# Kernel optimization log

Measured on AMD Instinct MI355X. Metric: run time of the kernel, lower is better.

Reference implementation:

```python
"""Hybrid decoder layer with Hymba-style parallel head groups (causal).

Per layer:
  h = x + W_out( concat[ GLA(head group A), dilated sliding-window attention(head group B) ] )
        where both groups read one RMSNorm(x) through one combined input projection
  h = h + memory cross-attention( RMSNorm(h), RMSNorm(mem) )
  h = h + gated conv-FFN( RMSNorm(h) )
after DEPTH layers: final RMSNorm.

Inputs : x (BATCH, SEQ, D_MODEL), mem (BATCH, MEM_LEN, D_MODEL), per-layer weights stacked
         on a leading DEPTH axis, one T5 relative-bias table rel_bias (REL_BUCKETS, DIL_HEADS)
         shared by all layers.
Output : (BATCH, SEQ, D_MODEL)
"""
import math, functools
import jax, jax.numpy as jnp
from jax import lax
import numpy as np

D_MODEL = 4096
BATCH = 4
SEQ = 4096
DEPTH = 1

MEM_LEN = 256
RMS_EPS = 1e-6
GLA_HEADS = 4
GLA_DV = D_MODEL // 2 // GLA_HEADS
GLA_DK = GLA_DV // 2
GLA_LOWRANK = 16
GLA_TAU = 16.0
GLA_CHUNK = 64
DIL_HEAD_DIM = 128
DIL_HEADS = D_MODEL // 2 // DIL_HEAD_DIM
DIL_CONFIGS = ((128, 1), (512, 4), (2048, 16))
REL_BUCKETS = 32
REL_MAX_DIST = 2048
XATTN_HEADS = 4
XATTN_HEAD_DIM = 128
XATTN_WIDTH = XATTN_HEADS * XATTN_HEAD_DIM
D_FF = ((8 * D_MODEL // 3 + 255) // 256) * 256
CONV_WIDTH = 3
MIX_WIDTH = GLA_HEADS * GLA_DV + DIL_HEADS * DIL_HEAD_DIM
NEG_INF = -1e30


def _proj_sizes():
    return (GLA_HEADS * GLA_DK,
            GLA_HEADS * GLA_DK,
            GLA_HEADS * GLA_DV,
            GLA_LOWRANK,
            GLA_HEADS * GLA_DV,
            DIL_HEADS * DIL_HEAD_DIM,
            DIL_HEADS * DIL_HEAD_DIM,
            DIL_HEADS * DIL_HEAD_DIM)


def rmsnorm(x, g):
    xf = x.astype(jnp.float32)
    y = xf * lax.rsqrt(jnp.mean(xf * xf, axis=-1, keepdims=True) + RMS_EPS)
    return (y * g.astype(jnp.float32)).astype(x.dtype)


def t5_bucket(dist):
    max_exact = REL_BUCKETS // 2
    d_f = jnp.maximum(dist, 1).astype(jnp.float32)
    large = max_exact + (jnp.log(d_f / max_exact) / math.log(REL_MAX_DIST / max_exact)
                         * (REL_BUCKETS - max_exact)).astype(jnp.int32)
    large = jnp.minimum(large, REL_BUCKETS - 1)
    return jnp.where(dist < max_exact, dist, large)


def gla_chunked(q, k, v, g_log):
    """Causal GLA: S_t = diag(a_t) S_{t-1} + k_t^T v_t, o_t = q_t S_t.
    q, k, g_log: (B, S, H, DK) float32 (g_log = log a_t <= 0); v: (B, S, H, DV).
    Returns (B, S, H, DV)."""
    B, S, H, DK = q.shape
    DV = v.shape[-1]
    C = GLA_CHUNK
    N = S // C

    def chunk(t):
        return t.reshape(B, N, C, H, -1).transpose(1, 0, 3, 2, 4)

    q, k, v, g = map(chunk, (q * DK ** -0.5, k, v, g_log))
    b = jnp.cumsum(g, axis=3)
    b_last = b[:, :, :, -1:, :]
    b_mid = b[:, :, :, C // 2:C // 2 + 1, :]
    q_start = q * jnp.exp(b)
    k_end = k * jnp.exp(b_last - b)
    chunk_decay = jnp.exp(b_last[:, :, :, 0, :])

    def step(state, inp):
        q_c, k_c, v_c, dec = inp
        o_c = jnp.einsum('bhcd,bhde->bhce', q_c, state)
        state = state * dec[..., None] + jnp.einsum('bhcd,bhce->bhde', k_c, v_c)
        return state, o_c

    state0 = jnp.zeros((B, H, DK, DV), jnp.float32)
    _, o_inter = lax.scan(step, state0, (q_start, k_end, v, chunk_decay))

    att = jnp.einsum('nbhcd,nbhjd->nbhcj', q * jnp.exp(b - b_mid), k * jnp.exp(b_mid - b))
    att = jnp.where(jnp.tril(jnp.ones((C, C), bool)), att, 0.0)
    o = o_inter + jnp.einsum('nbhcj,nbhje->nbhce', att, v)
    return o.transpose(1, 0, 3, 2, 4).reshape(B, S, H, DV)


def dilated_branch(q, k, v, dilation, steps, rel_bias):
    """One (window, dilation) configuration: each query attends to itself and the
    positions at distances d, 2d, ..., steps*d behind it. Keys are gathered by stride
    (reshape into residue classes mod d) and swept in banded blocks of `steps` queries.
    q, k, v: (B, S, H, E). Returns unnormalised output (B,S,H,E) f32, row max and
    softmax denominator (B,S,H) f32."""
    B, S, H, E = q.shape
    L = S // dilation
    nb = -(-L // steps)
    Lp = nb * steps

    def to_blocks(t):
        t = t.reshape(B, L, dilation, H, E)
        t = jnp.pad(t, ((0, 0), (0, Lp - L), (0, 0), (0, 0), (0, 0)))
        return t.reshape(B, nb, steps, dilation, H, E)

    def with_prev(t):
        prev = jnp.pad(t, ((0, 0), (1, 0), (0, 0), (0, 0), (0, 0), (0, 0)))[:, :-1]
        return jnp.concatenate([prev, t], axis=2)

    qb, kb, vb = to_blocks(q), to_blocks(k), to_blocks(v)
    kw, vw = with_prev(kb), with_prev(vb)
    logits = jnp.einsum('bnqrhe,bnkrhe->bnrhqk', qb, kw,
                        preferred_element_type=jnp.float32) * (E ** -0.5)

    qi = jnp.arange(steps)[:, None]
    kj = jnp.arange(2 * steps)[None, :]
    rel = qi + steps - kj
    band = (rel >= 0) & (rel <= steps)
    key_exists = (jnp.arange(nb)[:, None, None] * steps + kj[None] - steps) >= 0
    valid = band[None] & key_exists
    bias = rel_bias[t5_bucket(jnp.clip(rel, 0, steps) * dilation)].astype(jnp.float32)
    logits = logits + jnp.transpose(bias, (2, 0, 1))[None, None, None]
    logits = jnp.where(valid[None, :, None, None], logits, NEG_INF)

    m = jnp.max(logits, axis=-1)
    p = jnp.exp(logits - m[..., None])
    s = jnp.sum(p, axis=-1)
    o = jnp.einsum('bnrhqk,bnkrhe->bnqrhe', p.astype(v.dtype), vw,
                   preferred_element_type=jnp.float32)

    o = o.reshape(B, Lp, dilation, H, E)[:, :L].reshape(B, S, H, E)
    m = jnp.transpose(m, (0, 1, 4, 2, 3)).reshape(B, Lp, dilation, H)[:, :L].reshape(B, S, H)
    s = jnp.transpose(s, (0, 1, 4, 2, 3)).reshape(B, Lp, dilation, H)[:, :L].reshape(B, S, H)
    return o, m, s


def dilated_attention(q, k, v, rel_bias):
    outs = [dilated_branch(q, k, v, d, w // d, rel_bias) for (w, d) in DIL_CONFIGS]
    m_max = functools.reduce(jnp.maximum, [m for _, m, _ in outs])
    num = jnp.zeros(q.shape, jnp.float32)
    den = jnp.zeros(q.shape[:-1], jnp.float32)
    for o, m, s in outs:
        wgt = jnp.exp(m - m_max)
        num = num + wgt[..., None] * o
        den = den + wgt * s
    return num / den[..., None]


def memory_cross_attention(hn, memn, w_q, w_k, w_v, w_o):
    B, S, _ = hn.shape
    M = memn.shape[1]
    q = (hn @ w_q).reshape(B, S, XATTN_HEADS, XATTN_HEAD_DIM)
    k = (memn @ w_k).reshape(B, M, XATTN_HEADS, XATTN_HEAD_DIM)
    v = (memn @ w_v).reshape(B, M, XATTN_HEADS, XATTN_HEAD_DIM)
    logits = jnp.einsum('bshe,bmhe->bhsm', q, k,
                        preferred_element_type=jnp.float32) * (XATTN_HEAD_DIM ** -0.5)
    p = jax.nn.softmax(logits, axis=-1)
    o = jnp.einsum('bhsm,bmhe->bshe', p.astype(v.dtype), v).reshape(B, S, XATTN_WIDTH)
    return o @ w_o


def causal_dwconv(u, w, b):
    K = w.shape[0]
    S = u.shape[1]
    up = jnp.pad(u, ((0, 0), (K - 1, 0), (0, 0)))
    y = b
    for i in range(K):
        y = y + up[:, i:i + S] * w[i]
    return y


def hybrid_layer(x, mem, rel_bias, norm_mix_g, w_in, gla_w_gate2, gla_b_gate, gla_norm_g,
                 w_out, norm_xattn_g, mem_norm_g, w_xq, w_xk, w_xv, w_xo, norm_ffn_g,
                 w_ffn_gate, w_ffn_up, ffn_conv_w, ffn_conv_b, w_ffn_down):
    B, S, _ = x.shape
    f32 = jnp.float32

    hn = rmsnorm(x, norm_mix_g)
    proj = hn @ w_in
    split_at = np.cumsum(_proj_sizes())[:-1].tolist()
    gq, gk, gv, glr, gr, dq, dk, dv = jnp.split(proj, split_at, axis=-1)

    g_log = jax.nn.log_sigmoid((glr @ gla_w_gate2 + gla_b_gate).astype(f32)) / GLA_TAU
    o_gla = gla_chunked(gq.reshape(B, S, GLA_HEADS, GLA_DK).astype(f32),
                        gk.reshape(B, S, GLA_HEADS, GLA_DK).astype(f32),
                        gv.reshape(B, S, GLA_HEADS, GLA_DV).astype(f32),
                        g_log.reshape(B, S, GLA_HEADS, GLA_DK))
    o_gla = rmsnorm(o_gla, gla_norm_g) * jax.nn.silu(
        gr.astype(f32)).reshape(B, S, GLA_HEADS, GLA_DV)
    o_gla = o_gla.reshape(B, S, GLA_HEADS * GLA_DV)

    o_dil = dilated_attention(dq.reshape(B, S, DIL_HEADS, DIL_HEAD_DIM),
                              dk.reshape(B, S, DIL_HEADS, DIL_HEAD_DIM),
                              dv.reshape(B, S, DIL_HEADS, DIL_HEAD_DIM), rel_bias)
    o_dil = o_dil.reshape(B, S, DIL_HEADS * DIL_HEAD_DIM)

    mix = jnp.concatenate([o_gla, o_dil], axis=-1).astype(x.dtype) @ w_out
    h = x + mix

    h = h + memory_cross_attention(rmsnorm(h, norm_xattn_g), rmsnorm(mem, mem_norm_g),
                                   w_xq, w_xk, w_xv, w_xo)

    hn = rmsnorm(h, norm_ffn_g)
    gate = causal_dwconv(hn @ w_ffn_gate, ffn_conv_w, ffn_conv_b)
    h = h + (jax.nn.silu(gate) * (hn @ w_ffn_up)) @ w_ffn_down
    return h


def setup_inputs(seed: int = 0) -> dict:
    key = jax.random.key(seed)
    ks = jax.random.split(key, 22)
    f32 = jnp.float32

    def nrm(k, shape, scale):
        return jax.random.normal(k, shape, f32) * scale

    def gain(k, shape):
        return 1.0 + 0.05 * jax.random.normal(k, shape, f32)

    L = DEPTH
    n_cols = sum(_proj_sizes())
    return {
        'x': nrm(ks[0], (BATCH, SEQ, D_MODEL), 1.0),
        'mem': nrm(ks[1], (BATCH, MEM_LEN, D_MODEL), 1.0),
        'rel_bias': nrm(ks[2], (REL_BUCKETS, DIL_HEADS), 0.5),
        'norm_mix_g': gain(ks[3], (L, D_MODEL)),
        'w_in': nrm(ks[4], (L, D_MODEL, n_cols), D_MODEL ** -0.5),
        'gla_w_gate2': nrm(ks[5], (L, GLA_LOWRANK, GLA_HEADS * GLA_DK), GLA_LOWRANK ** -0.5),
        'gla_b_gate': nrm(ks[6], (L, GLA_HEADS * GLA_DK), 0.1),
        'gla_norm_g': gain(ks[7], (L, GLA_DV)),
        'w_out': nrm(ks[8], (L, MIX_WIDTH, D_MODEL), MIX_WIDTH ** -0.5),
        'norm_xattn_g': gain(ks[9], (L, D_MODEL)),
        'mem_norm_g': gain(ks[10], (L, D_MODEL)),
        'w_xq': nrm(ks[11], (L, D_MODEL, XATTN_WIDTH), D_MODEL ** -0.5),
        'w_xk': nrm(ks[12], (L, D_MODEL, XATTN_WIDTH), D_MODEL ** -0.5),
        'w_xv': nrm(ks[13], (L, D_MODEL, XATTN_WIDTH), D_MODEL ** -0.5),
        'w_xo': nrm(ks[14], (L, XATTN_WIDTH, D_MODEL), XATTN_WIDTH ** -0.5),
        'norm_ffn_g': gain(ks[15], (L, D_MODEL)),
        'w_ffn_gate': nrm(ks[16], (L, D_MODEL, D_FF), D_MODEL ** -0.5),
        'w_ffn_up': nrm(ks[17], (L, D_MODEL, D_FF), D_MODEL ** -0.5),
        'ffn_conv_w': nrm(ks[18], (L, CONV_WIDTH, D_FF), CONV_WIDTH ** -0.5),
        'ffn_conv_b': nrm(ks[19], (L, D_FF), 0.02),
        'w_ffn_down': nrm(ks[20], (L, D_FF, D_MODEL), D_FF ** -0.5),
        'final_norm_g': gain(ks[21], (D_MODEL,)),
    }


def reference(x, mem, rel_bias, norm_mix_g, w_in, gla_w_gate2, gla_b_gate, gla_norm_g,
              w_out, norm_xattn_g, mem_norm_g, w_xq, w_xk, w_xv, w_xo, norm_ffn_g,
              w_ffn_gate, w_ffn_up, ffn_conv_w, ffn_conv_b, w_ffn_down, final_norm_g):
    h = x
    for i in range(DEPTH):
        h = hybrid_layer(h, mem, rel_bias, norm_mix_g[i], w_in[i], gla_w_gate2[i],
                         gla_b_gate[i], gla_norm_g[i], w_out[i], norm_xattn_g[i],
                         mem_norm_g[i], w_xq[i], w_xk[i], w_xv[i], w_xo[i], norm_ffn_g[i],
                         w_ffn_gate[i], w_ffn_up[i], ffn_conv_w[i], ffn_conv_b[i],
                         w_ffn_down[i])
    return rmsnorm(h, final_norm_g)
```

## Files before the change

### kernel.hip

```cpp
#include <hip/hip_runtime.h>
#include <hip/hip_bf16.h>
#include <cstdio>
#include <cstdint>
#include <cmath>
#include <type_traits>
#ifndef MK_N_LAUNCHES
#define MK_N_LAUNCHES 1
#endif
namespace pg8 {
#define PG8_LAS __attribute__((address_space(3)))
typedef unsigned short bf16_t;
typedef short bf16x8 __attribute__((ext_vector_type(8)));
typedef float f32x4 __attribute__((ext_vector_type(4)));
typedef unsigned u32x4 __attribute__((ext_vector_type(4)));
constexpr int BM = 256, BK = 64, HALF = 128, HTB = HALF * BK * 2  , STAGE_BYTES = 8 * HTB, NXCD = 8, WGM = 8;

__host__ __device__ __forceinline__ int lds_byte(int r, int c) { const int st = (r >> 4) * 2 + (c >> 5), rr = r & 15, cc = c & 31, ob = rr * 64 + cc * 2; return st * 1024 + (ob ^ (((ob >> 9) & 1) << 5)); }
__host__ __device__ __forceinline__ void stage_rc(int b, int& R, int& C) { const int st = b / 1024, sb = b % 1024, swz = sb ^ (((sb >> 9) & 1) << 5); R = (st >> 1) * 16 + swz / 64; C = (st & 1) * 32 + (swz % 64) / 2; }
__host__ __device__ __forceinline__ int perm32(int rho) { const int n = rho >> 4, i = rho & 15; return 8 * (i >> 2) + 4 * n + (i & 3); }

struct Unit { int pm, pn; };
struct Gemm { const bf16_t* A; const bf16_t* Bt; int M, N, K; };

struct StaticOrder {
// ... 28 lines not shown
            if (colt < 1024) { base = gq; ld = 1024; c0 = colt; } else if (colt < 2048) { base = gk; ld = 1024; c0 = colt - 1024; }
            else if (colt < 4096) { base = gv; ld = 2048; c0 = colt - 2048; } else { base = gr; ld = 2048; c0 = colt - 4096; }
            const int col0 = c0 + wc * 32 + 8 * fq;
#pragma unroll
            for (int ai = 0; ai < 2; ++ai)
#pragma unroll
                for (int m = 0; m < 4; ++m) { bf16_t* rowp = base + (size_t)(row0 + ai * HALF + m * 16) * ld + col0;
#pragma unroll
                    for (int bj = 0; bj < 2; ++bj) { const f32x4 v0 = acc[ai][bj][m][0], v1 = acc[ai][bj][m][1];
                        u32x4 w; w.x = cvt_pk_bf16(v0[0], v0[1]); w.y = cvt_pk_bf16(v0[2], v0[3]); w.z = cvt_pk_bf16(v1[0], v1[1]); w.w = cvt_pk_bf16(v1[2], v1[3]);
                        __builtin_nontemporal_store(w, (u32x4*)(rowp + bj * HALF)); } }
        } else {
            const int c = colt - 6144, ten = c >> 11, h0 = (c & 2047) >> 7;
            bf16_t* base = dqkv + (size_t)ten * ((size_t)16384 * 2048) + wc * 32 + 8 * fq;
#pragma unroll
            for (int ai = 0; ai < 2; ++ai)
#pragma unroll
                for (int m = 0; m < 4; ++m) { const int row = row0 + ai * HALF + m * 16, b = row >> 12, sq = row & 4095;
#pragma unroll
                    for (int bj = 0; bj < 2; ++bj) { const f32x4 v0 = acc[ai][bj][m][0], v1 = acc[ai][bj][m][1];
                        u32x4 w; w.x = cvt_pk_bf16(v0[0], v0[1]); w.y = cvt_pk_bf16(v0[2], v0[3]); w.z = cvt_pk_bf16(v1[0], v1[1]); w.w = cvt_pk_bf16(v1[2], v1[3]);
                        __builtin_nontemporal_store(w, (u32x4*)(base + ((size_t)((b * 16 + h0 + bj) * 4096 + sq)) * 128)); } }
        }
    }
};
struct EpiScaleBf16 {
    static constexpr bool PERM = true, AFTER_DRAIN = false, PREFETCH = false, I8 = false; typedef f32x4 AccT;
    bf16_t* O; int ldc; const unsigned long long* ss; float inv_n;
    __device__ __forceinline__ void operator()(const f32x4 (&acc)[2][2][4][2], const Unit& u, int wr, int wc, int fr, int fq) const {
        const int row0 = u.pm * BM + wr * 64 + fr, col0 = u.pn * BM + wc * 32 + 8 * fq;
#pragma unroll
        for (int ai = 0; ai < 2; ++ai)
#pragma unroll
            for (int m = 0; m < 4; ++m) { const int row = row0 + ai * HALF + m * 16; const float rs = ss ? rstd_of(ss, row, inv_n) : 1.0f; bf16_t* rowp = O + (size_t)row * ldc + col0;
#pragma unroll
                for (int bj = 0; bj < 2; ++bj) { const f32x4 v0 = acc[ai][bj][m][0] * rs, v1 = acc[ai][bj][m][1] * rs;
                    u32x4 w; w.x = cvt_pk_bf16(v0[0], v0[1]); w.y = cvt_pk_bf16(v0[2], v0[3]); w.z = cvt_pk_bf16(v1[0], v1[1]); w.w = cvt_pk_bf16(v1[2], v1[3]);
                    *(u32x4*)(rowp + bj * HALF) = w; } }
    }
};
struct EpiResid {
    static constexpr bool PERM = true, AFTER_DRAIN = false, PREFETCH = false, I8 = false; typedef f32x4 AccT;
    const float* base32; const bf16_t* base16; bf16_t* hb; unsigned long long* ss; int ldc; unsigned* amax;
    __device__ __forceinline__ void operator()(const f32x4 (&acc)[2][2][4][2], const Unit& u, int wr, int wc, int fr, int fq) const {
        const int row0 = u.pm * BM + wr * 64 + fr, col0 = u.pn * BM + wc * 32 + 8 * fq;
        f32x4 bc[2][2], bn[2][2]; u32x4 hc[2], hn[2];
// ... 493 lines not shown
}
constexpr int NWAVES = 8;
#ifndef MK_N_LAUNCHES
#define MK_N_LAUNCHES 1
#endif
constexpr int NPH = 13;
constexpr int N_LAUNCHES = MK_N_LAUNCHES;
static_assert(N_LAUNCHES == 1 || N_LAUNCHES == NPH, "MK_N_LAUNCHES is 1 or 13");

#ifndef FFN_I8
#define FFN_I8 1
#endif
constexpr int NB = 4, SEQ = 4096, DM = 4096, M = NB * SEQ;
constexpr int MEMLEN = 256, MROWS = NB * MEMLEN;
constexpr int NIN = 12304, NPROJ = 12288;
constexpr int DFF = 11008, NGU = 2 * DFF;
constexpr int XW = 512;
constexpr float RMS_EPS = 1e-6f;

constexpr size_t MiB = 1u << 20;
constexpr size_t WS_CTL = 0, CTL_ZERO_BYTES = 1 * MiB;
constexpr size_t WS_BT = 1 * MiB;
constexpr size_t WS_Q0K0 = 1 * MiB + 64 * 1024;
constexpr size_t WS_WIN = 2 * MiB;
constexpr size_t WS_WLR = 98 * MiB;
constexpr size_t WS_WOUT = 99 * MiB;
constexpr size_t WS_WXQ = 131 * MiB;
constexpr size_t WS_WXKV = 135 * MiB;
constexpr size_t WS_WXO = 143 * MiB;
constexpr size_t WS_MEMN = 147 * MiB;
constexpr size_t WS_XKV = 155 * MiB;
constexpr size_t WS_WGU = 160 * MiB;
constexpr size_t WS_WDN = 332 * MiB;
constexpr size_t WS_DQKV = 160 * MiB;
constexpr size_t WS_GK = 352 * MiB;
constexpr size_t WS_GQ = 384 * MiB;
constexpr size_t WS_XN = 418 * MiB;
constexpr size_t WS_MIX = 546 * MiB;
constexpr size_t WS_GV = 546 * MiB;
constexpr size_t WS_VT = 610 * MiB;
constexpr size_t WS_GR = 674 * MiB;
constexpr size_t WS_KET = 738 * MiB;
constexpr size_t WS_ATT = 770 * MiB;
constexpr size_t WS_DEC = 778 * MiB;
constexpr size_t WS_OC = 780 * MiB;
constexpr size_t WS_LSE = 972 * MiB;
constexpr size_t WS_ACT = 546 * MiB;
constexpr size_t WS_HALO = 890 * MiB;
constexpr size_t WS_XQ = 980 * MiB;
constexpr size_t WS_XO = 996 * MiB;
constexpr size_t WS_GQ2 = 1012 * MiB;
constexpr size_t WS_H2Q = 980 * MiB;
constexpr size_t WS_END = 1044 * MiB;
constexpr size_t HALO_ONE = (size_t)256 * 2 * DFF * 4;
static_assert(WS_HALO + 3 * HALO_ONE <= WS_XQ && WS_ACT + (size_t)M * DFF * 2 <= WS_HALO && WS_WDN + (size_t)DM * DFF * 2 <= WS_XN && WS_WGU + (size_t)NGU * DM * 2 <= WS_WDN, "d_ws map");
static_assert(WS_OC + (size_t)3 * M * 2048 * 2 <= WS_LSE && WS_LSE + (size_t)3 * M * 16 * 2 * 4 <= WS_XQ && WS_GQ + (size_t)M * 1024 * 2 <= WS_XN, "d_ws map 2");
constexpr int CW_QUEUE = 2048;
constexpr int CW_BAR = 4096;
constexpr size_t CTL_COLMAX = 704 * 1024;
constexpr size_t CTL_AMAX = 800 * 1024;
constexpr size_t CTL_SS = 256 * 1024;

constexpr int LDS_BYTES = 147456;
constexpr int MISC_OFF = LDS_BYTES - 256;

#define GAS __attribute__((address_space(1)))
#define LAS __attribute__((address_space(3)))
typedef unsigned short bf16;
typedef unsigned v4u __attribute__((ext_vector_type(4)));
typedef unsigned v2u __attribute__((ext_vector_type(2)));
typedef float f32x4 __attribute__((ext_vector_type(4)));
typedef float f32x2 __attribute__((ext_vector_type(2)));
typedef float f32x16 __attribute__((ext_vector_type(16)));
typedef short bf16x8 __attribute__((ext_vector_type(8)));
typedef short s16x4 __attribute__((ext_vector_type(4)));
typedef short v4i16_t __attribute__((ext_vector_type(4)));
typedef GAS unsigned gu32;
#define RLX_AGENT __ATOMIC_RELAXED, __HIP_MEMORY_SCOPE_AGENT
#define LDS_WAIT() asm volatile("s_waitcnt lgkmcnt(0)" ::: "memory")
#define VM_WAIT() asm volatile("s_waitcnt vmcnt(0)" ::: "memory")
__device__ __forceinline__ unsigned f2bf(float f) { unsigned u = __builtin_bit_cast(unsigned, f); return (u + 0x7fffu + ((u >> 16) & 1u)) >> 16; }
__device__ __forceinline__ unsigned pk2(float lo, float hi) { return f2bf(lo) | (f2bf(hi) << 16); }
// ... 85 lines not shown
#pragma unroll
    for (int o = 1; o < 64; o <<= 1) v += __shfl_xor(v, o);
    return v;
}
__device__ const unsigned char kBucket[3][132] = {
 {0,1,2,3,4,5,6,7,8,9,10,11,12,13,14,15,16,16,16,16,16,16,17,17,17,17,17,17,17,17,18,18,18,18,18,18,18,18,18,18,19,19,19,19,19,19,19,19,19,19,19,19,19,19,20,20,20,20,20,20,20,20,20,20,20,20,20,20,20,20,20,20,20,21,21,21,21,21,21,21,21,21,21,21,21,21,21,21,21,21,21,21,21,21,21,21,21,21,21,22,22,22,22,22,22,22,22,22,22,22,22,22,22,22,22,22,22,22,22,22,22,22,22,22,22,22,22,22,22,0,0,0},
 {0,4,8,12,16,16,17,17,18,18,19,19,19,19,20,20,20,20,20,21,21,21,21,21,21,22,22,22,22,22,22,22,22,22,23,23,23,23,23,23,23,23,23,23,23,23,24,24,24,24,24,24,24,24,24,24,24,24,24,24,24,24,25,25,25,25,25,25,25,25,25,25,25,25,25,25,25,25,25,25,25,25,25,26,26,26,26,26,26,26,26,26,26,26,26,26,26,26,26,26,26,26,26,26,26,26,26,26,26,26,26,26,26,27,27,27,27,27,27,27,27,27,27,27,27,27,27,27,27,0,0,0},
 {0,16,18,19,20,21,21,22,22,23,23,23,24,24,24,24,25,25,25,25,25,26,26,26,26,26,26,26,26,27,27,27,27,27,27,27,27,27,27,28,28,28,28,28,28,28,28,28,28,28,28,28,29,29,29,29,29,29,29,29,29,29,29,29,29,29,29,29,29,29,30,30,30,30,30,30,30,30,30,30,30,30,30,30,30,30,30,30,30,30,30,30,30,30,30,31,31,31,31,31,31,31,31,31,31,31,31,31,31,31,31,31,31,31,31,31,31,31,31,31,31,31,31,31,31,31,31,31,31,0,0,0}};

constexpr int TR_SCR = 17408;
__device__ __forceinline__ void tr_item(const float* W, int ldw, bf16* WT, int ldt, int src_c0, int dst_r0, int nvalid, const float* gain, LAS float* scr, int kb, int lane) {
    const int k0 = 64 * kb, a = lane >> 4, c4 = 4 * (lane & 15);
#pragma unroll 8
    for (int i = 0; i < 16; ++i) { const int kk = 4 * i + a; f32x4 v = *(const GAS f32x4*)(W + (size_t)(k0 + kk) * ldw + src_c0 + c4); if (gain) v = v * gain[k0 + kk];
        LAS float* d = scr + kk * 65 + c4; d[0] = v.x; d[1] = v.y; d[2] = v.z; d[3] = v.w; }
    LDS_WAIT(); asm volatile("" ::: "memory");
    const int c = lane & 7;
#pragma unroll
    for (int j = 0; j < 8; ++j) { const int n = (lane >> 3) + 8 * j; const LAS float* s = scr + (8 * c) * 65 + n;
        v4u o; o.x = pk2(s[0 * 65], s[1 * 65]); o.y = pk2(s[2 * 65], s[3 * 65]); o.z = pk2(s[4 * 65], s[5 * 65]); o.w = pk2(s[6 * 65], s[7 * 65]);
        if (n < nvalid) *(GAS v4u*)(WT + (size_t)(dst_r0 + n) * ldt + k0 + 8 * c) = o; }
    LDS_WAIT(); asm volatile("" ::: "memory");
}
__device__ __forceinline__ void rms_row_to_bf16(const float* xrow, const float* g, bf16* orow, int lane) {
    const GAS f32x4* xr = (const GAS f32x4*)xrow + lane; const GAS f32x4* gr = (const GAS f32x4*)g + lane;
    f32x4 v[16]; float s = 0.f;
#pragma unroll
    for (int j = 0; j < 16; ++j) { v[j] = xr[64 * j]; s += (v[j].x * v[j].x + v[j].y * v[j].y) + (v[j].z * v[j].z + v[j].w * v[j].w); }
    const float r = 1.0f / sqrtf(wave_sum(s) * (1.0f / 4096.0f) + RMS_EPS);
    GAS v2u* o8 = (GAS v2u*)orow + lane;
#pragma unroll
    for (int j = 0; j < 16; ++j) { const f32x4 gg = gr[64 * j]; v2u o; o.x = pk2(v[j].x * r * gg.x, v[j].y * r * gg.y); o.y = pk2(v[j].z * r * gg.z, v[j].w * r * gg.w); o8[64 * j] = o; }
}

__device__ __forceinline__ void p0_first_token(Frame& F) {
    const int tid = tid_now(), lane = tid & 63, w = F.wave;
    LAS float* red = (LAS float*)F.lds;
    const float* x = F.kin[0]; const float* g = F.kin[3]; const float* W = F.kin[4];
    float* Q0K0 = (float*)(F.ws + WS_Q0K0);
    for (int cb = blockIdx.x; cb < 256; cb += F.G) {
        float xv[4][8]; float gg[8]; f32x4 w0[8], w1[8];
#pragma unroll
        for (int i = 0; i < 8; ++i) { gg[i] = g[tid + 512 * i]; const GAS f32x4* wp = (const GAS f32x4*)(W + (size_t)(tid + 512 * i) * NIN + 8 * cb); w0[i] = wp[0]; w1[i] = wp[1];
#pragma unroll
            for (int b = 0; b < 4; ++b) xv[b][i] = x[(size_t)b * SEQ * DM + tid + 512 * i]; }
        float acc[4][8], ss[4];
#pragma unroll
        for (int b = 0; b < 4; ++b) { ss[b] = 0.f;
#pragma unroll
            for (int c = 0; c < 8; ++c) acc[b][c] = 0.f; }
#pragma unroll
        for (int i = 0; i < 8; ++i) { const float wv[8] = {w0[i].x, w0[i].y, w0[i].z, w0[i].w, w1[i].x, w1[i].y, w1[i].z, w1[i].w};
#pragma unroll
            for (int b = 0; b < 4; ++b) { ss[b] += xv[b][i] * xv[b][i]; const float xg = xv[b][i] * gg[i];
#pragma unroll
                for (int c = 0; c < 8; ++c) acc[b][c] += xg * wv[c]; } }
#pragma unroll
        for (int b = 0; b < 4; ++b) { const float s2 = wave_sum(ss[b]); if (lane == 0) red[w * 40 + 32 + b] = s2;
#pragma unroll
            for (int c = 0; c < 8; ++c) { const float s = wave_sum(acc[b][c]); if (lane == 0) red[w * 40 + b * 8 + c] = s; } }
        __syncthreads();
        if (tid < 32) { float s = 0.f, q = 0.f;
#pragma unroll
            for (int k = 0; k < 8; ++k) { s += red[k * 40 + tid]; q += red[k * 40 + 32 + (tid >> 3)]; }
            Q0K0[(tid >> 3) * 2048 + 8 * cb + (tid & 7)] = s * (1.0f / sqrtf(q * (1.0f / 4096.0f) + RMS_EPS)); }
        __syncthreads();
    }
}
__device__ __forceinline__ void p0_prologue(Frame& F) {
    const int tid = tid_now(), lane = tid & 63;
    LAS float* scr = (LAS float*)(F.lds + F.wave * TR_SCR);
    const int gw = F.vcu * NWAVES + F.wave, NGW = F.G * NWAVES;
    bf16* Win = (bf16*)(F.ws + WS_WIN); bf16* Wlr = (bf16*)(F.ws + WS_WLR); bf16* Wout = (bf16*)(F.ws + WS_WOUT); bf16* Wxq = (bf16*)(F.ws + WS_WXQ); bf16* Wxkv = (bf16*)(F.ws + WS_WXKV); bf16* Wxo = (bf16*)(F.ws + WS_WXO);
    constexpr int I_INA = 64 * (4096 / 64), I_INB = 64 * (8192 / 64), I_LR = 64, I_OUT = 64 * 64, I_XQ = 64 * 8, I_XO = 8 * 64;
    constexpr int NIT = I_INA + I_INB + I_LR + I_OUT + 3 * I_XQ + I_XO;
    for (int it = gw; it < NIT; it += NGW) {
        int r = it;
        if (r < I_INA) { const int nb = r % 64, kb = r / 64; tr_item(F.kin[4], NIN, Win, DM, 64 * nb, 64 * nb, 64, nullptr, scr, kb, lane); continue; } r -= I_INA;
        if (r < I_INB) { const int nb = r % 128, kb = r / 128; tr_item(F.kin[4], NIN, Win, DM, 4112 + 64 * nb, 4096 + 64 * nb, 64, nullptr, scr, kb, lane); continue; } r -= I_INB;
        if (r < I_LR) { tr_item(F.kin[4], NIN, Wlr, DM, 4096, 0, 16, nullptr, scr, r, lane); continue; } r -= I_LR;
        if (r < I_OUT) { const int nb = r % 64, kb = r / 64; tr_item(F.kin[8], DM, Wout, DM, 64 * nb, 64 * nb, 64, nullptr, scr, kb, lane); continue; } r -= I_OUT;
        if (r < I_XQ) { const int nb = r % 8, kb = r / 8; tr_item(F.kin[11], XW, Wxq, DM, 64 * nb, 64 * nb, 64, F.kin[9], scr, kb, lane); continue; } r -= I_XQ;
        if (r < I_XQ) { const int nb = r % 8, kb = r / 8; tr_item(F.kin[12], XW, Wxkv, DM, 64 * nb, 64 * nb, 64, nullptr, scr, kb, lane); continue; } r -= I_XQ;
        if (r < I_XQ) { const int nb = r % 8, kb = r / 8; tr_item(F.kin[13], XW, Wxkv, DM, 64 * nb, 512 + 64 * nb, 64, nullptr, scr, kb, lane); continue; } r -= I_XQ;
        { const int nb = r % 64, kb = r / 64; tr_item(F.kin[14], DM, Wxo, XW, 64 * nb, 64 * nb, 64, nullptr, scr, kb, lane); }
    }
    bf16* XN = (bf16*)(F.ws + WS_XN); bf16* MEMN = (bf16*)(F.ws + WS_MEMN);
    for (int m = gw; m < M + MROWS; m += NGW) {
        if (m < M) rms_row_to_bf16(F.kin[0] + (size_t)m * DM, F.kin[3], XN + (size_t)m * DM, lane);
        else rms_row_to_bf16(F.kin[1] + (size_t)(m - M) * DM, F.kin[10], MEMN + (size_t)(m - M) * DM, lane);
    }
    float* BT = (float*)(F.ws + WS_BT);
    for (int i = blockIdx.x * 512 + tid; i < 3 * 16 * 132; i += F.G * 512) { const int rel = i % 132, h = (i / 132) % 16, cfg = i / (132 * 16);
        BT[i] = rel < 129 ? F.kin[2][kBucket[cfg][rel] * 16 + h] * 11.313708498984761f : 0.f; }
}
__device__ __forceinline__ void absmax_item(const float* W, int ldw, int src_c0, const float* gain, unsigned* cmax, int kb, int lane) {
    const int k0 = 64 * kb, a = lane >> 4, c4 = 4 * (lane & 15);
    f32x4 m = {0.f, 0.f, 0.f, 0.f};
#pragma unroll 8
    for (int i = 0; i < 16; ++i) { const int kk = 4 * i + a; const f32x4 v = *(const GAS f32x4*)(W + (size_t)(k0 + kk) * ldw + src_c0 + c4) * gain[k0 + kk];
        m.x = fmaxf(m.x, fabsf(v.x)); m.y = fmaxf(m.y, fabsf(v.y)); m.z = fmaxf(m.z, fabsf(v.z)); m.w = fmaxf(m.w, fabsf(v.w)); }
#pragma unroll
    for (int o = 16; o < 64; o <<= 1) { m.x = fmaxf(m.x, __shfl_xor(m.x, o)); m.y = fmaxf(m.y, __shfl_xor(m.y, o)); m.z = fmaxf(m.z, __shfl_xor(m.z, o)); m.w = fmaxf(m.w, __shfl_xor(m.w, o)); }
    if (lane < 16) { unsigned* p = cmax + src_c0 + c4; atomicMax(p, __float_as_uint(m.x)); atomicMax(p + 1, __float_as_uint(m.y)); atomicMax(p + 2, __float_as_uint(m.z)); atomicMax(p + 3, __float_as_uint(m.w)); }
}
__device__ __forceinline__ void quant_item(const float* W, int ldw, signed char* WQ, int ldq, int src_c0, int dst_r0, const float* gain, const unsigned* cmax, LAS float* scr, int kb, int lane) {
    const int k0 = 64 * kb, a = lane >> 4, c4 = 4 * (lane & 15);
#pragma unroll 8
    for (int i = 0; i < 16; ++i) { const int kk = 4 * i + a; const f32x4 v = *(const GAS f32x4*)(W + (size_t)(k0 + kk) * ldw + src_c0 + c4) * gain[k0 + kk];
        LAS float* d = scr + kk * 65 + c4; d[0] = v.x; d[1] = v.y; d[2] = v.z; d[3] = v.w; }
    LDS_WAIT(); asm volatile("" ::: "memory");
    const int c = lane & 3;
#pragma unroll
    for (int j = 0; j < 4; ++j) { const int n = (lane >> 2) + 16 * j; const LAS float* s = scr + (16 * c) * 65 + n;
        const float cm = __uint_as_float(cmax[src_c0 + n]); const float inv = cm > 0.f ? 127.0f / cm : 0.f;
        unsigned wq[4];
#pragma unroll
        for (int q = 0; q < 4; ++q) { unsigned acc = 0u;
#pragma unroll
            for (int e = 0; e < 4; ++e) { const float r = fminf(fmaxf(__builtin_rintf(s[(4 * q + e) * 65] * inv), -127.f), 127.f); acc |= ((unsigned)(int)r & 0xffu) << (8 * e); }
            wq[q] = acc; }
        v4u o = {wq[0], wq[1], wq[2], wq[3]};
        *(GAS v4u*)(WQ + (size_t)(dst_r0 + n) * ldq + k0 + 16 * c) = o; }
    LDS_WAIT(); asm volatile("" ::: "memory");
}

constexpr int FW_IG = 64 * (DFF / 64), FW_ID = (DFF / 64) * 64, FW_ALL = 2 * FW_IG + FW_ID;
constexpr int FW_P6_LO = 2 * FW_IG - 3584, FW_P6_HI = 2 * FW_IG;
constexpr int FW_P9_LO = FW_ALL - (FFN_I8 ? 4608 : 8192), FW_P9_HI = FW_ALL;
template <int MODE  >
__device__ __forceinline__ void ffn_weight_item(Frame& F, int r, LAS float* scr, int lane) {
    bf16* Wgu = (bf16*)(F.ws + WS_WGU); bf16* Wdn = (bf16*)(F.ws + WS_WDN); unsigned* cmax = (unsigned*)(F.ws + WS_CTL + CTL_COLMAX);
    if (r < 2 * FW_IG) { const int up = r >= FW_IG ? 1 : 0; const int rr = r - up * FW_IG; const int nb = rr % 172, kb = rr / 172, c0 = 64 * nb; const float* W = up ? F.kin[17] : F.kin[16];
        const int drow = 256 * (c0 >> 7) + 128 * up + (c0 & 127);
        if constexpr (MODE == 1) absmax_item(W, DFF, c0, F.kin[15], cmax + up * DFF, kb, lane);
        else if constexpr (FFN_I8) quant_item(W, DFF, (signed char*)Wgu, DM, c0, drow, F.kin[15], cmax + up * DFF, scr, kb, lane);
        else tr_item(W, DFF, Wgu, DM, c0, drow, 64, F.kin[15], scr, kb, lane);
        return; }
    if constexpr (MODE == 0) { r -= 2 * FW_IG; const int nb = r % 64, kb = r / 64; tr_item(F.kin[20], DM, Wdn, DFF, 64 * nb, 64 * nb, 64, nullptr, scr, kb, lane); }
}
template <int MODE> __device__ __forceinline__ void ffn_weights(Frame& F, int lo, int hi, int iw, int nw) {
    const int lane = tid_now() & 63; LAS float* scr = (LAS float*)(F.lds + F.wave * TR_SCR);
    for (int it = lo + iw; it < hi; it += nw) ffn_weight_item<MODE>(F, it, scr, lane);
}
constexpr int PP = 520;
constexpr int PREP_GLR = 0, PREP_QM = 8192, PREP_KM = 8192 + 64 * PP * 2;
static_assert(PREP_KM + 64 * PP * 2 <= MISC_OFF, "prep LDS");
__device__ __forceinline__ void gla_prep_unit(Frame& F, int b, int n) {
    const int tid = tid_now(), lane = tid & 63, w = F.wave;
    const int t0 = b * SEQ + 64 * n;
    const bf16* XN = (const bf16*)(F.ws + WS_XN); const bf16* Wlr = (const bf16*)(F.ws + WS_WLR);
    const bf16* GQ = (const bf16*)(F.ws + WS_GQ); bf16* GQ2 = (bf16*)(F.ws + WS_GQ2); const bf16* GK = (const bf16*)(F.ws + WS_GK);
    bf16* KET = (bf16*)(F.ws + WS_KET); bf16* ATT = (bf16*)(F.ws + WS_ATT); float* DEC = (float*)(F.ws + WS_DEC);
    LAS float* glr = (LAS float*)(F.lds + PREP_GLR);
    LAS bf16* QMs = (LAS bf16*)(F.lds + PREP_QM); LAS bf16* KMs = (LAS bf16*)(F.lds + PREP_KM);
    {
        const int rg = w & 3, kh = w >> 2, rr = lane & 15, kg = lane >> 4;
        const bf16* ap = XN + (size_t)(t0 + 16 * rg + rr) * DM + kh * 2048 + 8 * kg; const bf16* bp = Wlr + (size_t)rr * DM + kh * 2048 + 8 * kg;
        f32x4 acc = {0.f, 0.f, 0.f, 0.f};
#pragma unroll 8
        for (int s = 0; s < 64; ++s) { const bf16x8 a = *(const GAS bf16x8*)(ap + 32 * s), bq = *(const GAS bf16x8*)(bp + 32 * s); acc = __builtin_amdgcn_mfma_f32_16x16x32_bf16(a, bq, acc, 0, 0, 0); }
#pragma unroll
        for (int i = 0; i < 4; ++i) glr[(kh * 64 + 16 * rg + 4 * kg + i) * 16 + rr] = acc[i];
    }
    __syncthreads();
    for (int i = tid; i < 1024; i += 512) glr[i] += glr[1024 + i];
// ... 274 lines not shown
    F.kin = (const float* const __attribute__((address_space(4)))*)__builtin_amdgcn_kernarg_segment_ptr();
    if (threadIdx.x < 64) F.MISC[threadIdx.x] = 0u;
    __syncthreads();
    XcdBarrier bar; bar.bar = (unsigned*)(F.ctl + CW_BAR); bar.x = 0; bar.st = nullptr;
    if (N_LAUNCHES == 1) bar = xcd_barrier_post((unsigned*)(F.ctl + CW_BAR), F.MISC + 8);
#define GRID_BAR() do { if (N_LAUNCHES == 1) xcd_barrier(bar); } while (0)
    const int lo = args.ph_lo, hi = args.ph_hi;
#ifndef PH_MASK
#define PH_MASK 0x1fff
#endif
#define IN(k) ((((PH_MASK) >> (k)) & 1) && lo <= (k) && (k) < hi)
#define BOTH(k) (IN(k) && IN((k) + 1))
#ifndef DUPMASK
#define DUPMASK 0
#endif
#ifndef XBAR
#define XBAR 0
#endif
#define DUPK(k, ...) { __VA_ARGS__ } if constexpr ((((DUPMASK) >> (k)) & 1) != 0) { __syncthreads(); { __VA_ARGS__ } }
#define GRID_BARX() do { GRID_BAR(); if constexpr (XBAR != 0) GRID_BAR(); } while (0)
    unsigned long long* SS1 = (unsigned long long*)(F.ws + WS_CTL + CTL_SS); unsigned long long* SS2 = SS1 + M; unsigned long long* SS3 = SS2 + M;
    const int gw = F.vcu * NWAVES + F.wave, NGW = F.G * NWAVES;

    if (IN(0)) { DUPK(0, p0_first_token(F); p0_prologue(F);)
#ifdef DUP_P0FT
        __syncthreads(); p0_first_token(F); __syncthreads(); p0_first_token(F); __syncthreads(); p0_first_token(F); __syncthreads(); p0_first_token(F);
#endif
        if (BOTH(0)) GRID_BARX(); }
    if (IN(1)) {
        { pg8::Gemm g{(const bf16*)(F.ws + WS_XN), (const bf16*)(F.ws + WS_WIN), M, NPROJ, DM}; pg8::StaticOrder S; S.init(M, NPROJ, F.G, (int)blockIdx.x);
          pg8::EpiProj E{(bf16*)(F.ws + WS_GQ), (bf16*)(F.ws + WS_GK), (bf16*)(F.ws + WS_GV), (bf16*)(F.ws + WS_GR), (bf16*)(F.ws + WS_DQKV)};
          pg8::gemm_phase<pg8::EpiProj, pg8::StaticOrder, PG_ALIGN, PG_SP2>(F.lds, g, S, E);
#ifdef DUP_P1NULL
          { pg8::EpiNull E0{}; pg8::Gemm g2{(const bf16*)(F.ws + WS_XN), (const bf16*)(F.ws + WS_WIN), M, 3072, DM}; pg8::StaticOrder S2; S2.init(M, 3072, F.G, (int)blockIdx.x); pg8::gemm_phase<pg8::EpiNull, pg8::StaticOrder, PG_ALIGN, PG_SP2>(F.lds, g2, S2, E0); pg8::gemm_phase<pg8::EpiNull, pg8::StaticOrder, PG_ALIGN, PG_SP2>(F.lds, g2, S2, E0); pg8::gemm_phase<pg8::EpiNull, pg8::StaticOrder, PG_ALIGN, PG_SP2>(F.lds, g2, S2, E0); pg8::gemm_phase<pg8::EpiNull, pg8::StaticOrder, PG_ALIGN, PG_SP2>(F.lds, g2, S2, E0); }
#endif
          }
        if (BOTH(1)) GRID_BARX();
    }
    if (IN(2)) { DUPK(2, for (int u = blockIdx.x; u < NB * 64; u += F.G) gla_prep_unit(F, u >> 6, u & 63);) if (BOTH(2)) GRID_BARX(); }
    if (IN(3)) {
#ifdef PRE_ATT_VARIANT
        {
            gu32* qctr = F.ctl + CW_QUEUE + 64;
#define NEXT_ITEM(dst) do { if (tid_now() == 0) F.MISC[16] = __hip_atomic_fetch_add(qctr, 1u, RLX_AGENT); __syncthreads(); dst = __builtin_amdgcn_readfirstlane((int)F.MISC[16]); __syncthreads(); } while (0)
            int L; NEXT_ITEM(L);
            if (L < 3072) {
                ABlk cur = dil_item(F.ws, L); att::Seam<att::bf16> S; int par = 0;
                att::causal_swa_prime<PRE_ATT_VARIANT, att::bf16, att::bf16>(cur, F.ldsg, S);
                unsigned char* const wsp = F.ws; auto itf = [wsp](int l) { return dil_item(wsp, l); };
                for (;;) { int Ln; NEXT_ITEM(Ln); const bool last = Ln >= 3072; const int Lx = last ? L : Ln;
                    att::causal_swa_block<PRE_ATT_VARIANT, att::bf16, att::bf16>(cur, Lx, itf, par, F.ldsg, S);
                    if (last) break; L = Ln; cur = dil_item(F.ws, L); par ^= 1; }
            }
#undef NEXT_ITEM
            __syncthreads();
// ... 123 lines not shown
```

Measured before the change: 5.388 ms.

## Quantize dilated-attention QKV input projection to int8 with per-row/column scales

Splits the combined input-projection GEMM so the GLA half stays bf16, while the 6144 dilated-attention QKV columns run as an int8 GEMM. Weights get per-column absmax scales computed in the prologue, followed by a quantize pass after an added grid barrier. Activations get per-row scales produced during the RMSNorm pass. A new epilogue dequantizes with row times column scales and writes the bf16 QKV layout. This cuts the MMA cost and the weight/activation bandwidth of that slice, at the price of extra prologue work, one more grid barrier, and int8 rounding error in the attention inputs.

```diff
diff --git a/kernel.hip b/kernel.hip
--- a/kernel.hip
+++ b/kernel.hip
@@ -74,6 +74,28 @@
                         u32x4 w; w.x = cvt_pk_bf16(v0[0], v0[1]); w.y = cvt_pk_bf16(v0[2], v0[3]); w.z = cvt_pk_bf16(v1[0], v1[1]); w.w = cvt_pk_bf16(v1[2], v1[3]);
                         __builtin_nontemporal_store(w, (u32x4*)(base + ((size_t)((b * 16 + h0 + bj) * 4096 + sq)) * 128)); } }
         }
+    }
+};
+struct EpiProjQ {
+    static constexpr bool PERM = true, AFTER_DRAIN = false, PREFETCH = false, I8 = true; typedef i32x4 AccT;
+    bf16_t* dqkv; const float* rsc; const unsigned* cmax;
+    __device__ __forceinline__ void operator()(const i32x4 (&acc)[2][2][4][2], const Unit& u, int wr, int wc, int fr, int fq) const {
+        const int c = u.pn * BM, ten = c >> 11, h0 = (c & 2047) >> 7; const int row0 = u.pm * BM + wr * 64 + fr;
+        bf16_t* base = dqkv + (size_t)ten * ((size_t)16384 * 2048) + wc * 32 + 8 * fq;
+        float cs[2][8];
+#pragma unroll
+        for (int bj = 0; bj < 2; ++bj) { const u32x4 m0 = *(const u32x4*)(cmax + c + bj * HALF + wc * 32 + 8 * fq), m1 = *(const u32x4*)(cmax + c + bj * HALF + wc * 32 + 8 * fq + 4);
+            cs[bj][0] = __uint_as_float(m0.x) * (1.0f / 127.0f); cs[bj][1] = __uint_as_float(m0.y) * (1.0f / 127.0f); cs[bj][2] = __uint_as_float(m0.z) * (1.0f / 127.0f); cs[bj][3] = __uint_as_float(m0.w) * (1.0f / 127.0f);
+            cs[bj][4] = __uint_as_float(m1.x) * (1.0f / 127.0f); cs[bj][5] = __uint_as_float(m1.y) * (1.0f / 127.0f); cs[bj][6] = __uint_as_float(m1.z) * (1.0f / 127.0f); cs[bj][7] = __uint_as_float(m1.w) * (1.0f / 127.0f); }
+#pragma unroll
+        for (int ai = 0; ai < 2; ++ai)
+#pragma unroll
+            for (int m = 0; m < 4; ++m) { const int row = row0 + ai * HALF + m * 16, b = row >> 12, sq = row & 4095; const float rs = rsc[row];
+#pragma unroll
+                for (int bj = 0; bj < 2; ++bj) { const i32x4 a0 = acc[ai][bj][m][0], a1 = acc[ai][bj][m][1];
+                    u32x4 w; w.x = cvt_pk_bf16((float)a0[0] * (rs * cs[bj][0]), (float)a0[1] * (rs * cs[bj][1])); w.y = cvt_pk_bf16((float)a0[2] * (rs * cs[bj][2]), (float)a0[3] * (rs * cs[bj][3]));
+                    w.z = cvt_pk_bf16((float)a1[0] * (rs * cs[bj][4]), (float)a1[1] * (rs * cs[bj][5])); w.w = cvt_pk_bf16((float)a1[2] * (rs * cs[bj][6]), (float)a1[3] * (rs * cs[bj][7]));
+                    __builtin_nontemporal_store(w, (u32x4*)(base + ((size_t)((b * 16 + h0 + bj) * 4096 + sq)) * 128)); } }
     }
 };
 struct EpiScaleBf16 {
@@ -613,6 +635,9 @@
 constexpr size_t WS_CTL = 0, CTL_ZERO_BYTES = 1 * MiB;
 constexpr size_t WS_BT = 1 * MiB;
 constexpr size_t WS_Q0K0 = 1 * MiB + 64 * 1024;
+constexpr size_t WS_RSC1 = 1 * MiB + 128 * 1024;
+constexpr size_t WS_XNQ = 780 * MiB;
+constexpr size_t WS_WINQ = 2 * MiB + (size_t)6144 * 4096 * 2;
 constexpr size_t WS_WIN = 2 * MiB;
 constexpr size_t WS_WLR = 98 * MiB;
 constexpr size_t WS_WOUT = 99 * MiB;
@@ -649,6 +674,7 @@
 constexpr int CW_QUEUE = 2048;
 constexpr int CW_BAR = 4096;
 constexpr size_t CTL_COLMAX = 704 * 1024;
+constexpr size_t CTL_CMAX1 = 864 * 1024;
 constexpr size_t CTL_AMAX = 800 * 1024;
 constexpr size_t CTL_SS = 256 * 1024;
 
@@ -780,15 +806,58 @@
         if (n < nvalid) *(GAS v4u*)(WT + (size_t)(dst_r0 + n) * ldt + k0 + 8 * c) = o; }
     LDS_WAIT(); asm volatile("" ::: "memory");
 }
-__device__ __forceinline__ void rms_row_to_bf16(const float* xrow, const float* g, bf16* orow, int lane) {
+constexpr float CM_WIDEN = 1.0f;
+__device__ __forceinline__ void absmax_item(const float* W, int ldw, int src_c0, const float* gain, unsigned* cmax, int kb, int lane) {
+    const int k0 = 64 * kb, a = lane >> 4, c4 = 4 * (lane & 15);
+    f32x4 m = {0.f, 0.f, 0.f, 0.f};
+#pragma unroll 8
+    for (int i = 0; i < 16; ++i) { const int kk = 4 * i + a; const f32x4 v = *(const GAS f32x4*)(W + (size_t)(k0 + kk) * ldw + src_c0 + c4) * (gain ? gain[k0 + kk] : 1.0f);
+        m.x = fmaxf(m.x, fabsf(v.x)); m.y = fmaxf(m.y, fabsf(v.y)); m.z = fmaxf(m.z, fabsf(v.z)); m.w = fmaxf(m.w, fabsf(v.w)); }
+#pragma unroll
+    for (int o = 16; o < 64; o <<= 1) { m.x = fmaxf(m.x, __shfl_xor(m.x, o)); m.y = fmaxf(m.y, __shfl_xor(m.y, o)); m.z = fmaxf(m.z, __shfl_xor(m.z, o)); m.w = fmaxf(m.w, __shfl_xor(m.w, o)); }
+    if (lane < 16) { unsigned* p = cmax + c4;   atomicMax(p, __float_as_uint(m.x)); atomicMax(p + 1, __float_as_uint(m.y)); atomicMax(p + 2, __float_as_uint(m.z)); atomicMax(p + 3, __float_as_uint(m.w)); }
+}
+__device__ __forceinline__ void quant_item(const float* W, int ldw, signed char* WQ, int ldq, int src_c0, int dst_r0, const float* gain, const unsigned* cmax, LAS float* scr, int kb, int lane) {
+    const int k0 = 64 * kb, a = lane >> 4, c4 = 4 * (lane & 15);
+#pragma unroll 8
+    for (int i = 0; i < 16; ++i) { const int kk = 4 * i + a; const f32x4 v = *(const GAS f32x4*)(W + (size_t)(k0 + kk) * ldw + src_c0 + c4) * (gain ? gain[k0 + kk] : 1.0f);
+        LAS float* d = scr + kk * 65 + c4; d[0] = v.x; d[1] = v.y; d[2] = v.z; d[3] = v.w; }
+    LDS_WAIT(); asm volatile("" ::: "memory");
+    const int c = lane & 3;
+#pragma unroll
+    for (int j = 0; j < 4; ++j) { const int n = (lane >> 2) + 16 * j; const LAS float* s = scr + (16 * c) * 65 + n;
+        const float cm = __uint_as_float(cmax[n]) * CM_WIDEN; const float inv = cm > 0.f ? 127.0f / cm : 0.f;
+        unsigned wq[4];
+#pragma unroll
+        for (int q = 0; q < 4; ++q) { unsigned acc = 0u;
+#pragma unroll
+            for (int e = 0; e < 4; ++e) { const float r = fminf(fmaxf(__builtin_rintf(s[(4 * q + e) * 65] * inv), -127.f), 127.f); acc |= ((unsigned)(int)r & 0xffu) << (8 * e); }
+            wq[q] = acc; }
+        v4u o = {wq[0], wq[1], wq[2], wq[3]};
+        *(GAS v4u*)(WQ + (size_t)(dst_r0 + n) * ldq + k0 + 16 * c) = o; }
+    LDS_WAIT(); asm volatile("" ::: "memory");
+}
+
+__device__ __forceinline__ void rms_row_to_bf16(const float* xrow, const float* g, bf16* orow, int lane, signed char* qrow = nullptr, float* qscale = nullptr) {
     const GAS f32x4* xr = (const GAS f32x4*)xrow + lane; const GAS f32x4* gr = (const GAS f32x4*)g + lane;
     f32x4 v[16]; float s = 0.f;
 #pragma unroll
     for (int j = 0; j < 16; ++j) { v[j] = xr[64 * j]; s += (v[j].x * v[j].x + v[j].y * v[j].y) + (v[j].z * v[j].z + v[j].w * v[j].w); }
     const float r = 1.0f / sqrtf(wave_sum(s) * (1.0f / 4096.0f) + RMS_EPS);
-    GAS v2u* o8 = (GAS v2u*)orow + lane;
-#pragma unroll
-    for (int j = 0; j < 16; ++j) { const f32x4 gg = gr[64 * j]; v2u o; o.x = pk2(v[j].x * r * gg.x, v[j].y * r * gg.y); o.y = pk2(v[j].z * r * gg.z, v[j].w * r * gg.w); o8[64 * j] = o; }
+    GAS v2u* o8 = (GAS v2u*)orow + lane; float mx = 0.f;
+#pragma unroll
+    for (int j = 0; j < 16; ++j) { const f32x4 gg = gr[64 * j]; v[j] = (f32x4){v[j].x * r * gg.x, v[j].y * r * gg.y, v[j].z * r * gg.z, v[j].w * r * gg.w};
+        v2u o; o.x = pk2(v[j].x, v[j].y); o.y = pk2(v[j].z, v[j].w); o8[64 * j] = o;
+        mx = fmaxf(mx, fmaxf(fmaxf(fabsf(v[j].x), fabsf(v[j].y)), fmaxf(fabsf(v[j].z), fabsf(v[j].w)))); }
+    if (qrow) {
+#pragma unroll
+        for (int o = 1; o < 64; o <<= 1) mx = fmaxf(mx, __shfl_xor(mx, o));
+        const float inv = mx > 0.f ? 127.0f / mx : 0.f; GAS unsigned* q4 = (GAS unsigned*)qrow + lane;
+#pragma unroll
+        for (int j = 0; j < 16; ++j) { const int a = (int)__builtin_rintf(v[j].x * inv), b = (int)__builtin_rintf(v[j].y * inv), c = (int)__builtin_rintf(v[j].z * inv), d = (int)__builtin_rintf(v[j].w * inv);
+            q4[64 * j] = ((unsigned)a & 0xffu) | (((unsigned)b & 0xffu) << 8) | (((unsigned)c & 0xffu) << 16) | (((unsigned)d & 0xffu) << 24); }
+        if (lane == 0) *qscale = mx * (1.0f / 127.0f);
+    }
 }
 
 __device__ __forceinline__ void p0_first_token(Frame& F) {
@@ -830,12 +899,14 @@
     LAS float* scr = (LAS float*)(F.lds + F.wave * TR_SCR);
     const int gw = F.vcu * NWAVES + F.wave, NGW = F.G * NWAVES;
     bf16* Win = (bf16*)(F.ws + WS_WIN); bf16* Wlr = (bf16*)(F.ws + WS_WLR); bf16* Wout = (bf16*)(F.ws + WS_WOUT); bf16* Wxq = (bf16*)(F.ws + WS_WXQ); bf16* Wxkv = (bf16*)(F.ws + WS_WXKV); bf16* Wxo = (bf16*)(F.ws + WS_WXO);
-    constexpr int I_INA = 64 * (4096 / 64), I_INB = 64 * (8192 / 64), I_LR = 64, I_OUT = 64 * 64, I_XQ = 64 * 8, I_XO = 8 * 64;
-    constexpr int NIT = I_INA + I_INB + I_LR + I_OUT + 3 * I_XQ + I_XO;
+    constexpr int I_INA = 64 * (4096 / 64), I_INB = 64 * (2048 / 64), I_INQ = 64 * (6144 / 64), I_LR = 64, I_OUT = 64 * 64, I_XQ = 64 * 8, I_XO = 8 * 64;
+    constexpr int NIT = I_INA + I_INB + I_INQ + I_LR + I_OUT + 3 * I_XQ + I_XO;
+    unsigned* cmax1 = (unsigned*)(F.ws + WS_CTL + CTL_CMAX1);
     for (int it = gw; it < NIT; it += NGW) {
         int r = it;
         if (r < I_INA) { const int nb = r % 64, kb = r / 64; tr_item(F.kin[4], NIN, Win, DM, 64 * nb, 64 * nb, 64, nullptr, scr, kb, lane); continue; } r -= I_INA;
-        if (r < I_INB) { const int nb = r % 128, kb = r / 128; tr_item(F.kin[4], NIN, Win, DM, 4112 + 64 * nb, 4096 + 64 * nb, 64, nullptr, scr, kb, lane); continue; } r -= I_INB;
+        if (r < I_INB) { const int nb = r % 32, kb = r / 32; tr_item(F.kin[4], NIN, Win, DM, 4112 + 64 * nb, 4096 + 64 * nb, 64, nullptr, scr, kb, lane); continue; } r -= I_INB;
+        if (r < I_INQ) { const int nb = r % 96, kb = r / 96; absmax_item(F.kin[4], NIN, 6160 + 64 * nb, nullptr, cmax1 + 64 * nb, kb, lane); continue; } r -= I_INQ;
         if (r < I_LR) { tr_item(F.kin[4], NIN, Wlr, DM, 4096, 0, 16, nullptr, scr, r, lane); continue; } r -= I_LR;
         if (r < I_OUT) { const int nb = r % 64, kb = r / 64; tr_item(F.kin[8], DM, Wout, DM, 64 * nb, 64 * nb, 64, nullptr, scr, kb, lane); continue; } r -= I_OUT;
         if (r < I_XQ) { const int nb = r % 8, kb = r / 8; tr_item(F.kin[11], XW, Wxq, DM, 64 * nb, 64 * nb, 64, F.kin[9], scr, kb, lane); continue; } r -= I_XQ;
@@ -845,44 +916,13 @@
     }
     bf16* XN = (bf16*)(F.ws + WS_XN); bf16* MEMN = (bf16*)(F.ws + WS_MEMN);
     for (int m = gw; m < M + MROWS; m += NGW) {
-        if (m < M) rms_row_to_bf16(F.kin[0] + (size_t)m * DM, F.kin[3], XN + (size_t)m * DM, lane);
+        if (m < M) rms_row_to_bf16(F.kin[0] + (size_t)m * DM, F.kin[3], XN + (size_t)m * DM, lane, (signed char*)(F.ws + WS_XNQ) + (size_t)m * DM, (float*)(F.ws + WS_RSC1) + m);
         else rms_row_to_bf16(F.kin[1] + (size_t)(m - M) * DM, F.kin[10], MEMN + (size_t)(m - M) * DM, lane);
     }
     float* BT = (float*)(F.ws + WS_BT);
     for (int i = blockIdx.x * 512 + tid; i < 3 * 16 * 132; i += F.G * 512) { const int rel = i % 132, h = (i / 132) % 16, cfg = i / (132 * 16);
         BT[i] = rel < 129 ? F.kin[2][kBucket[cfg][rel] * 16 + h] * 11.313708498984761f : 0.f; }
 }
-__device__ __forceinline__ void absmax_item(const float* W, int ldw, int src_c0, const float* gain, unsigned* cmax, int kb, int lane) {
-    const int k0 = 64 * kb, a = lane >> 4, c4 = 4 * (lane & 15);
-    f32x4 m = {0.f, 0.f, 0.f, 0.f};
-#pragma unroll 8
-    for (int i = 0; i < 16; ++i) { const int kk = 4 * i + a; const f32x4 v = *(const GAS f32x4*)(W + (size_t)(k0 + kk) * ldw + src_c0 + c4) * gain[k0 + kk];
-        m.x = fmaxf(m.x, fabsf(v.x)); m.y = fmaxf(m.y, fabsf(v.y)); m.z = fmaxf(m.z, fabsf(v.z)); m.w = fmaxf(m.w, fabsf(v.w)); }
-#pragma unroll
-    for (int o = 16; o < 64; o <<= 1) { m.x = fmaxf(m.x, __shfl_xor(m.x, o)); m.y = fmaxf(m.y, __shfl_xor(m.y, o)); m.z = fmaxf(m.z, __shfl_xor(m.z, o)); m.w = fmaxf(m.w, __shfl_xor(m.w, o)); }
-    if (lane < 16) { unsigned* p = cmax + src_c0 + c4; atomicMax(p, __float_as_uint(m.x)); atomicMax(p + 1, __float_as_uint(m.y)); atomicMax(p + 2, __float_as_uint(m.z)); atomicMax(p + 3, __float_as_uint(m.w)); }
-}
-__device__ __forceinline__ void quant_item(const float* W, int ldw, signed char* WQ, int ldq, int src_c0, int dst_r0, const float* gain, const unsigned* cmax, LAS float* scr, int kb, int lane) {
-    const int k0 = 64 * kb, a = lane >> 4, c4 = 4 * (lane & 15);
-#pragma unroll 8
-    for (int i = 0; i < 16; ++i) { const int kk = 4 * i + a; const f32x4 v = *(const GAS f32x4*)(W + (size_t)(k0 + kk) * ldw + src_c0 + c4) * gain[k0 + kk];
-        LAS float* d = scr + kk * 65 + c4; d[0] = v.x; d[1] = v.y; d[2] = v.z; d[3] = v.w; }
-    LDS_WAIT(); asm volatile("" ::: "memory");
-    const int c = lane & 3;
-#pragma unroll
-    for (int j = 0; j < 4; ++j) { const int n = (lane >> 2) + 16 * j; const LAS float* s = scr + (16 * c) * 65 + n;
-        const float cm = __uint_as_float(cmax[src_c0 + n]); const float inv = cm > 0.f ? 127.0f / cm : 0.f;
-        unsigned wq[4];
-#pragma unroll
-        for (int q = 0; q < 4; ++q) { unsigned acc = 0u;
-#pragma unroll
-            for (int e = 0; e < 4; ++e) { const float r = fminf(fmaxf(__builtin_rintf(s[(4 * q + e) * 65] * inv), -127.f), 127.f); acc |= ((unsigned)(int)r & 0xffu) << (8 * e); }
-            wq[q] = acc; }
-        v4u o = {wq[0], wq[1], wq[2], wq[3]};
-        *(GAS v4u*)(WQ + (size_t)(dst_r0 + n) * ldq + k0 + 16 * c) = o; }
-    LDS_WAIT(); asm volatile("" ::: "memory");
-}
-
 constexpr int FW_IG = 64 * (DFF / 64), FW_ID = (DFF / 64) * 64, FW_ALL = 2 * FW_IG + FW_ID;
 constexpr int FW_P6_LO = 2 * FW_IG - 3584, FW_P6_HI = 2 * FW_IG;
 constexpr int FW_P9_LO = FW_ALL - (FFN_I8 ? 4608 : 8192), FW_P9_HI = FW_ALL;
@@ -891,8 +931,8 @@
     bf16* Wgu = (bf16*)(F.ws + WS_WGU); bf16* Wdn = (bf16*)(F.ws + WS_WDN); unsigned* cmax = (unsigned*)(F.ws + WS_CTL + CTL_COLMAX);
     if (r < 2 * FW_IG) { const int up = r >= FW_IG ? 1 : 0; const int rr = r - up * FW_IG; const int nb = rr % 172, kb = rr / 172, c0 = 64 * nb; const float* W = up ? F.kin[17] : F.kin[16];
         const int drow = 256 * (c0 >> 7) + 128 * up + (c0 & 127);
-        if constexpr (MODE == 1) absmax_item(W, DFF, c0, F.kin[15], cmax + up * DFF, kb, lane);
-        else if constexpr (FFN_I8) quant_item(W, DFF, (signed char*)Wgu, DM, c0, drow, F.kin[15], cmax + up * DFF, scr, kb, lane);
+        if constexpr (MODE == 1) absmax_item(W, DFF, c0, F.kin[15], cmax + up * DFF + c0, kb, lane);
+        else if constexpr (FFN_I8) quant_item(W, DFF, (signed char*)Wgu, DM, c0, drow, F.kin[15], cmax + up * DFF + c0, scr, kb, lane);
         else tr_item(W, DFF, Wgu, DM, c0, drow, 64, F.kin[15], scr, kb, lane);
         return; }
     if constexpr (MODE == 0) { r -= 2 * FW_IG; const int nb = r % 64, kb = r / 64; tr_item(F.kin[20], DM, Wdn, DFF, 64 * nb, 64 * nb, 64, nullptr, scr, kb, lane); }
@@ -900,6 +940,14 @@
 template <int MODE> __device__ __forceinline__ void ffn_weights(Frame& F, int lo, int hi, int iw, int nw) {
     const int lane = tid_now() & 63; LAS float* scr = (LAS float*)(F.lds + F.wave * TR_SCR);
     for (int it = lo + iw; it < hi; it += nw) ffn_weight_item<MODE>(F, it, scr, lane);
+}
+
+__device__ __forceinline__ void p0_quant_win(Frame& F) {
+    const int lane = tid_now() & 63; LAS float* scr = (LAS float*)(F.lds + F.wave * TR_SCR);
+    const int gw = F.vcu * NWAVES + F.wave, NGW = F.G * NWAVES;
+    const unsigned* cmax1 = (const unsigned*)(F.ws + WS_CTL + CTL_CMAX1);
+    for (int r = gw; r < 64 * 96; r += NGW) { const int nb = r % 96, kb = r / 96;
+        quant_item(F.kin[4], NIN, (signed char*)(F.ws + WS_WINQ), DM, 6160 + 64 * nb, 64 * nb, nullptr, cmax1 + 64 * nb, scr, kb, lane); }
 }
 constexpr int PP = 520;
 constexpr int PREP_GLR = 0, PREP_QM = 8192, PREP_KM = 8192 + 64 * PP * 2;
@@ -1220,15 +1268,18 @@
     unsigned long long* SS1 = (unsigned long long*)(F.ws + WS_CTL + CTL_SS); unsigned long long* SS2 = SS1 + M; unsigned long long* SS3 = SS2 + M;
     const int gw = F.vcu * NWAVES + F.wave, NGW = F.G * NWAVES;
 
-    if (IN(0)) { DUPK(0, p0_first_token(F); p0_prologue(F);)
+    if (IN(0)) { DUPK(0, p0_first_token(F); p0_prologue(F);) GRID_BAR(); p0_quant_win(F);
 #ifdef DUP_P0FT
         __syncthreads(); p0_first_token(F); __syncthreads(); p0_first_token(F); __syncthreads(); p0_first_token(F); __syncthreads(); p0_first_token(F);
 #endif
         if (BOTH(0)) GRID_BARX(); }
     if (IN(1)) {
-        { pg8::Gemm g{(const bf16*)(F.ws + WS_XN), (const bf16*)(F.ws + WS_WIN), M, NPROJ, DM}; pg8::StaticOrder S; S.init(M, NPROJ, F.G, (int)blockIdx.x);
+        { pg8::Gemm g{(const bf16*)(F.ws + WS_XN), (const bf16*)(F.ws + WS_WIN), M, 6144, DM}; pg8::StaticOrder S; S.init(M, 6144, F.G, (int)blockIdx.x);
           pg8::EpiProj E{(bf16*)(F.ws + WS_GQ), (bf16*)(F.ws + WS_GK), (bf16*)(F.ws + WS_GV), (bf16*)(F.ws + WS_GR), (bf16*)(F.ws + WS_DQKV)};
           pg8::gemm_phase<pg8::EpiProj, pg8::StaticOrder, PG_ALIGN, PG_SP2>(F.lds, g, S, E);
+          { pg8::Gemm gq{(const bf16*)(F.ws + WS_XNQ), (const bf16*)(F.ws + WS_WINQ), M, 6144, DM / 2}; pg8::StaticOrder Sq; Sq.init(M, 6144, F.G, (int)blockIdx.x);
+            pg8::EpiProjQ Eq{(bf16*)(F.ws + WS_DQKV), (const float*)(F.ws + WS_RSC1), (const unsigned*)(F.ws + WS_CTL + CTL_CMAX1)};
+            pg8::gemm_phase<pg8::EpiProjQ, pg8::StaticOrder, PG_ALIGN, PG_SP2>(F.lds, gq, Sq, Eq); }
 #ifdef DUP_P1NULL
           { pg8::EpiNull E0{}; pg8::Gemm g2{(const bf16*)(F.ws + WS_XN), (const bf16*)(F.ws + WS_WIN), M, 3072, DM}; pg8::StaticOrder S2; S2.init(M, 3072, F.G, (int)blockIdx.x); pg8::gemm_phase<pg8::EpiNull, pg8::StaticOrder, PG_ALIGN, PG_SP2>(F.lds, g2, S2, E0); pg8::gemm_phase<pg8::EpiNull, pg8::StaticOrder, PG_ALIGN, PG_SP2>(F.lds, g2, S2, E0); pg8::gemm_phase<pg8::EpiNull, pg8::StaticOrder, PG_ALIGN, PG_SP2>(F.lds, g2, S2, E0); pg8::gemm_phase<pg8::EpiNull, pg8::StaticOrder, PG_ALIGN, PG_SP2>(F.lds, g2, S2, E0); }
 #endif
```

Measured after the change: 5.176 ms. -3.9%, faster.
